# Performance work log

Measured on AMD Instinct MI355X. Metric: run time of the kernel, lower is better.

## Reference

```python
import jax, jax.numpy as jnp
from jax import lax

D_MODEL = 1024
BATCH = 4
SEQ = 8192
DEPTH = 1
DEC_BATCH = 16
DEC_SEQ = 32
PAST_LEN = 2048

CHUNK = 64
EPS = 1e-6
ROPE_BASE = 10000.0
H_RET = 4
W_RET = D_MODEL // 2
DH_RET = W_RET // H_RET
H_ML = 4
W_ML = D_MODEL // 2
DH_ML = W_ML // H_ML
CONV_W = 4
PEER_HEADS = 8
N_KEYS = 128
N_EXPERTS = N_KEYS * N_KEYS
PEER_TOPK = 16
PEER_DQ = 256
PEER_DQ_HALF = PEER_DQ // 2
PEER_BLOCK = 256
D_PLE = 256
N_IN = 4 * W_RET + 3 * W_ML + 2 * H_ML + 2 * D_MODEL


def rmsnorm(x, g):
    xf = x.astype(jnp.float32)
    y = xf * lax.rsqrt(jnp.mean(xf * xf, axis=-1, keepdims=True) + EPS)
    return (y * g.astype(jnp.float32)).astype(x.dtype)


def head_rmsnorm(y, g):
    B, T, H, d = y.shape
    y = y * lax.rsqrt(jnp.mean(y * y, axis=-1, keepdims=True) + EPS)
    return y.reshape(B, T, H * d) * g.astype(jnp.float32)


def rope(x, pos):
    half = x.shape[-1] // 2
    inv = ROPE_BASE ** (-jnp.arange(half, dtype=jnp.float32) / half)
    ang = pos.astype(jnp.float32)[:, None] * inv[None, :]
    cos = jnp.cos(ang)[None, :, None, :]
    sin = jnp.sin(ang)[None, :, None, :]
    x1, x2 = x[..., :half], x[..., half:]
    return jnp.concatenate([x1 * cos - x2 * sin, x1 * sin + x2 * cos], axis=-1)


def split_cols(z):
    sizes = (W_RET, W_RET, W_RET, W_RET, W_ML, W_ML, W_ML, H_ML, H_ML, D_MODEL, D_MODEL)
    out = []
    off = 0
    for s in sizes:
        out.append(z[..., off:off + s])
        off += s
    return out


def causal_conv(x, buf, w, b):
    T = x.shape[1]
    xp = jnp.concatenate([buf, x], axis=1)
    y = b + xp[:, 0:T] * w[0]
    for j in range(1, CONV_W):
        y = y + xp[:, j:j + T] * w[j]
    return y, xp[:, T:]


def retention_chunkwise(q, k, v, s0):
    B, T, H, dk = q.shape
    dv = v.shape[-1]
    L = min(CHUNK, T)
    nc = T // L
    to_c = lambda t: t.reshape(B, nc, L, H, t.shape[-1]).transpose(0, 3, 1, 2, 4)
    q, k, v = to_c(q), to_c(k), to_c(v)
    lg = jnp.log1p(-jnp.exp2(-5.0 - jnp.arange(H, dtype=jnp.float32)))
    idx = jnp.arange(L, dtype=jnp.float32)
    diff = idx[:, None] - idx[None, :]
    dmask = jnp.where(diff >= 0, jnp.exp(lg[:, None, None] * jnp.maximum(diff, 0.0)), 0.0)
    scores = jnp.einsum('bhcid,bhcsd->bhcis', q, k) * dmask[None, :, None]
    o = jnp.einsum('bhcis,bhcse->bhcie', scores, v)
    w_end = jnp.exp(lg[:, None] * (L - 1 - idx)[None, :])
    ds = jnp.einsum('bhcsd,bhcse->bhcde', k * w_end[None, :, None, :, None], v)
    g_chunk = jnp.exp(lg * L)[None, :, None, None]

    def step(s, ds_c):
        return g_chunk * s + ds_c, s

    s_fin, s_prev = lax.scan(step, s0, jnp.moveaxis(ds, 2, 0))
    s_prev = jnp.moveaxis(s_prev, 0, 2)
    w_read = jnp.exp(lg[:, None] * (idx + 1.0)[None, :])
    o = o + jnp.einsum('bhcid,bhcde->bhcie', q * w_read[None, :, None, :, None], s_prev)
    return o.transpose(0, 2, 3, 1, 4).reshape(B, T, H, dv), s_fin


def mlstm_chunkwise(q, k, v, ig, fg, c0, n0, m0):
    B, T, H, dk = q.shape
    L = min(CHUNK, T)
    nc = T // L
    to_c = lambda t: t.reshape(B, nc, L, H, t.shape[-1]).transpose(1, 0, 3, 2, 4)
    to_cg = lambda t: t.reshape(B, nc, L, H).transpose(1, 0, 3, 2)
    causal = jnp.tril(jnp.ones((L, L), dtype=bool))

    def step(carry, xs):
        c, n, m = carry
        qc, kc, vc, ic, lfc = xs
        F = jnp.cumsum(lfc, axis=-1)
        log_d = jnp.where(causal, ic[..., None, :] + F[..., :, None] - F[..., None, :], -jnp.inf)
        inter = m[..., None] + F
        m_t = jnp.maximum(inter, jnp.max(log_d, axis=-1))
        dw = jnp.exp(log_d - m_t[..., None])
        a = jnp.exp(inter - m_t)
        s = jnp.einsum('bhid,bhsd->bhis', qc, kc) * dw
        num = jnp.einsum('bhis,bhse->bhie', s, vc) + a[..., None] * jnp.einsum('bhid,bhde->bhie', qc, c)
        den = jnp.sum(s, axis=-1) + a * jnp.einsum('bhid,bhd->bhi', qc, n)
        hc = num / jnp.maximum(jnp.abs(den), jnp.exp(-m_t))[..., None]
        m_new = m_t[..., -1]
        w_end = jnp.exp(ic + F[..., -1:] - F - m_new[..., None])
        a_end = jnp.exp(m + F[..., -1] - m_new)
        kw = kc * w_end[..., None]
        c_new = a_end[..., None, None] * c + jnp.einsum('bhsd,bhse->bhde', kw, vc)
        n_new = a_end[..., None] * n + jnp.sum(kw, axis=-2)
        return (c_new, n_new, m_new), hc

    logf = jax.nn.log_sigmoid(fg)
    (c, n, m), h = lax.scan(step, (c0, n0, m0), (to_c(q), to_c(k), to_c(v), to_cg(ig), to_cg(logf)))
    h = h.transpose(1, 0, 3, 2, 4).reshape(B, T, H, -1)
    return h, c, n, m


def peer_ffn(h, w_pq, peer_keys, peer_u, peer_v):
    B, T, D = h.shape
    n = B * T
    nb = -(-n // PEER_BLOCK)
    flat = jnp.pad(h.reshape(n, D), ((0, nb * PEER_BLOCK - n), (0, 0)))

    def one_block(xb):
        q = (xb @ w_pq).reshape(PEER_BLOCK, PEER_HEADS, 2, PEER_DQ_HALF)
        s = jnp.einsum('tnhd,nhkd->tnhk', q, peer_keys).astype(jnp.float32)
        s1, i1 = lax.top_k(s[:, :, 0], PEER_TOPK)
        s2, i2 = lax.top_k(s[:, :, 1], PEER_TOPK)
        cand = (s1[..., :, None] + s2[..., None, :]).reshape(PEER_BLOCK, PEER_HEADS, PEER_TOPK * PEER_TOPK)
        sc, ci = lax.top_k(cand, PEER_TOPK)
        e = (jnp.take_along_axis(i1, ci // PEER_TOPK, axis=-1) * N_KEYS
             + jnp.take_along_axis(i2, ci % PEER_TOPK, axis=-1))
        g = jax.nn.softmax(sc, axis=-1)
        act = jax.nn.gelu(jnp.einsum('td,tnkd->tnk', xb, peer_u[e]).astype(jnp.float32), approximate=False)
        return jnp.einsum('tnk,tnkd->td', (g * act).astype(xb.dtype), peer_v[e])

    out = lax.map(one_block, flat.reshape(nb, PEER_BLOCK, D))
    return out.reshape(nb * PEER_BLOCK, D)[:n].reshape(B, T, D)


def hybrid_layer(x, p, pos, s_ret, c_ml, n_ml, m_ml, conv_buf,
                 g_mix, w_in, g_ret_gn, w_mq, w_mk, conv_w, conv_b, b_i, b_f, g_ml_gn, w_skip,
                 w_up_r, w_up_m, w_out, g_ffn, w_pq, peer_keys, peer_u, peer_v, g_ple, w_pg, w_ple):
    B, T, _ = x.shape
    f32 = jnp.float32
    dt = x.dtype
    h = rmsnorm(x, g_mix)
    z = h @ w_in
    q_r, k_r, v_r, gt_r, xm, v_m, o_m, i_m, f_m, gate_r, gate_m = split_cols(z)
    heads = lambda t, H: t.astype(f32).reshape(B, T, H, -1)
    q_r = rope(heads(q_r, H_RET), pos)
    k_r = rope(heads(k_r, H_RET), pos) * (DH_RET ** -0.5)
    o_ret, s_ret_new = retention_chunkwise(q_r, k_r, heads(v_r, H_RET), s_ret.astype(f32))
    y_r = jax.nn.silu(gt_r.astype(f32)) * head_rmsnorm(o_ret, g_ret_gn)
    xc, conv_new = causal_conv(xm, conv_buf.astype(dt), conv_w, conv_b)
    c = jax.nn.silu(xc.astype(f32))
    ch = c.reshape(B, T, H_ML, DH_ML)
    q_m = jnp.einsum('bthd,hde->bthe', ch, w_mq.astype(f32))
    k_m = jnp.einsum('bthd,hde->bthe', ch, w_mk.astype(f32)) * (DH_ML ** -0.5)
    ig = i_m.astype(f32) + b_i.astype(f32)
    fg = f_m.astype(f32) + b_f.astype(f32)
    h_m, c_new, n_new, m_new = mlstm_chunkwise(q_m, k_m, heads(v_m, H_ML), ig, fg,
                                               c_ml.astype(f32), n_ml.astype(f32), m_ml.astype(f32))
    y_m = jax.nn.sigmoid(o_m.astype(f32)) * (head_rmsnorm(h_m, g_ml_gn) + w_skip.astype(f32) * c)
    merged = (jax.nn.sigmoid(gate_r) * (y_r.astype(dt) @ w_up_r)
              + jax.nn.sigmoid(gate_m) * (y_m.astype(dt) @ w_up_m))
    x = x + merged @ w_out
    x = x + peer_ffn(rmsnorm(x, g_ffn), w_pq, peer_keys, peer_u, peer_v)
    x = x + (p @ w_ple) * jax.nn.sigmoid(rmsnorm(x, g_ple) @ w_pg)
    return x, s_ret_new, c_new, n_new, m_new, conv_new


def setup_inputs(seed: int = 0) -> dict:
    key = jax.random.key(seed)
    ks = jax.random.split(key, 32)
    f32 = jnp.float32
    nrm = lambda k, shape, scale: scale * jax.random.normal(k, shape, f32)
    gain = lambda k, shape: 1.0 + 0.05 * jax.random.normal(k, shape, f32)
    return {
        "x_prompt": nrm(ks[0], (BATCH, SEQ, D_MODEL), 1.0),
        "x_sample": nrm(ks[1], (DEC_BATCH, DEC_SEQ, D_MODEL), 1.0),
        "p_prompt": nrm(ks[2], (DEPTH, BATCH, SEQ, D_PLE), 1.0),
        "p_sample": nrm(ks[3], (DEPTH, DEC_BATCH, DEC_SEQ, D_PLE), 1.0),
        "state_ret": nrm(ks[4], (DEPTH, DEC_BATCH, H_RET, DH_RET, DH_RET), 0.5),
        "state_mlstm_C": nrm(ks[5], (DEPTH, DEC_BATCH, H_ML, DH_ML, DH_ML), 0.3),
        "state_mlstm_n": nrm(ks[6], (DEPTH, DEC_BATCH, H_ML, DH_ML), 0.3),
        "state_mlstm_m": nrm(ks[7], (DEPTH, DEC_BATCH, H_ML), 1.0),
        "state_conv": nrm(ks[8], (DEPTH, DEC_BATCH, CONV_W - 1, W_ML), 1.0),
        "g_mix": gain(ks[9], (DEPTH, D_MODEL)),
        "w_in": nrm(ks[10], (DEPTH, D_MODEL, N_IN), D_MODEL ** -0.5),
        "g_ret_gn": gain(ks[11], (DEPTH, W_RET)),
        "w_mq": nrm(ks[12], (DEPTH, H_ML, DH_ML, DH_ML), DH_ML ** -0.5),
        "w_mk": nrm(ks[13], (DEPTH, H_ML, DH_ML, DH_ML), DH_ML ** -0.5),
        "conv_w": nrm(ks[14], (DEPTH, CONV_W, W_ML), CONV_W ** -0.5),
        "conv_b": nrm(ks[15], (DEPTH, W_ML), 0.02),
        "b_i": nrm(ks[16], (DEPTH, H_ML), 0.1),
        "b_f": jnp.linspace(3.0, 6.0, H_ML, dtype=f32)[None, :] + nrm(ks[17], (DEPTH, H_ML), 0.1),
        "g_ml_gn": gain(ks[18], (DEPTH, W_ML)),
        "w_skip": gain(ks[19], (DEPTH, W_ML)),
        "w_up_r": nrm(ks[20], (DEPTH, W_RET, D_MODEL), W_RET ** -0.5),
        "w_up_m": nrm(ks[21], (DEPTH, W_ML, D_MODEL), W_ML ** -0.5),
        "w_out": nrm(ks[22], (DEPTH, D_MODEL, D_MODEL), D_MODEL ** -0.5),
        "g_ffn": gain(ks[23], (DEPTH, D_MODEL)),
        "w_pq": nrm(ks[24], (DEPTH, D_MODEL, PEER_HEADS * PEER_DQ), D_MODEL ** -0.5),
        "peer_keys": nrm(ks[25], (DEPTH, PEER_HEADS, 2, N_KEYS, PEER_DQ_HALF), PEER_DQ_HALF ** -0.5),
        "peer_u": nrm(ks[26], (DEPTH, N_EXPERTS, D_MODEL), D_MODEL ** -0.5),
        "peer_v": nrm(ks[27], (DEPTH, N_EXPERTS, D_MODEL), 0.1),
        "g_ple": gain(ks[28], (DEPTH, D_MODEL)),
        "w_pg": nrm(ks[29], (DEPTH, D_MODEL, D_MODEL), D_MODEL ** -0.5),
        "w_ple": nrm(ks[30], (DEPTH, D_PLE, D_MODEL), D_PLE ** -0.5),
        "g_final": gain(ks[31], (D_MODEL,)),
    }


def reference(x_prompt, x_sample, p_prompt, p_sample, state_ret, state_mlstm_C, state_mlstm_n,
# ... rest of the reference not shown
```

## Files before the change

### kernel.hip

```cpp
#include <hip/hip_runtime.h>
#include <hip/hip_cooperative_groups.h>
#include <cstdio>
namespace cg = cooperative_groups;

typedef unsigned short bfu;
typedef __attribute__((ext_vector_type(8))) short bf16x8;
typedef __attribute__((ext_vector_type(16))) float f32x16;

#define MT 33280
#define MP 32768
#define NTHREADS 256
#define EPS 1e-6f

struct Params {
  const float *xp, *xs, *pp, *ps, *st_ret, *st_C, *st_n, *st_m, *st_conv, *g_mix, *w_in, *g_ret_gn, *w_mq,
      *w_mk, *conv_w, *conv_b, *b_i, *b_f, *g_ml_gn, *w_skip, *w_up_r, *w_up_m, *w_out, *g_ffn, *w_pq,
      *peer_keys, *peer_u, *peer_v, *g_ple, *w_pg, *w_ple, *g_final;
  float* out;
  char* ws;
};

constexpr size_t O_WT_IN = 0;
constexpr size_t O_WT_UPR = O_WT_IN + 5632ull * 1024 * 2;
constexpr size_t O_WT_UPM = O_WT_UPR + 1024ull * 512 * 2;
// ... 623 lines not shown
  if (idx < 2048) {
    it.prompt = true; it.b = idx >> 9; it.h = (idx >> 7) & 3; it.c = idx & 127; it.row0 = it.b * 8192 + it.c * 64;
    it.L = 64; it.T = 8192; it.chunk = it.b * 128 + it.c; it.bh = it.b * 4 + it.h;
    it.vt_off = ((size_t)(it.bh * 128)) * 8192 + it.c * 64;
  } else {
    int si = idx - 2048; it.prompt = false; it.b = si >> 2; it.h = si & 3; it.c = 0; it.row0 = MP + it.b * 32;
    it.L = 32; it.T = 32; it.chunk = 512 + it.b; it.bh = it.b * 4 + it.h;
    it.vt_off = SB_T + ((size_t)(it.bh * 128)) * 32;
  }
  return it;
}
__device__ __forceinline__ bfu* ds_ptr(const Params& P, int mixer, int idx) {
  if (idx < 2048) return (bfu*)P.out + ((size_t)(mixer * 2048 + idx)) * 16384;
  return (bfu*)(P.ws + O_DSS) + ((size_t)(mixer * 64 + (idx - 2048))) * 16384;
}
__device__ __forceinline__ float ret_lg(int h) { return log1pf(-exp2f(-5.f - (float)h)); }

__device__ void phaseA_item(const Params& P, int mixer, int idx, char* smem) {
  const int tid = threadIdx.x, lane = tid & 63, w = tid >> 6, wm = w & 1, wn = w >> 1;
  Item it = decode_item(idx);
  bfu* sK = (bfu*)smem; bfu* sV = sK + 128 * 72;
  float* sw = (float*)(sV + 128 * 72);
  float* sm = sw + 64;
  const int L = it.L, h = it.h;
  const bfu* Ksrc = (const bfu*)(P.ws + SLOT(mixer == 0 ? 3 : 13)) + (size_t)it.row0 * 512 + h * 128;
  const bfu* Vsrc = (const bfu*)(P.ws + SLOT(mixer == 0 ? 4 : 7)) + it.vt_off;
  uint4 kreg[4], vreg[4];
#pragma unroll
  for (int i = 0; i < 4; ++i) {
    int id = tid + i * 256, s = id & 63, dc = (id >> 6) * 8;
    kreg[i] = make_uint4(0, 0, 0, 0);
    if (s < L) kreg[i] = *(const uint4*)(Ksrc + (size_t)s * 512 + dc);
    int e = id >> 3, sc = (id & 7) * 8;
    vreg[i] = make_uint4(0, 0, 0, 0);
    if (sc < L) vreg[i] = *(const uint4*)(Vsrc + (size_t)e * it.T + sc);
  }
  if (mixer == 0) {
    if (tid < 64) { float lg = ret_lg(h); sw[tid] = tid < L ? __expf(lg * (float)(L - 1 - tid)) : 0.f; }
  } else {
    const float* FL = (const float*)(P.ws + O_FL); const float* UC = (const float*)(P.ws + O_UC);
    float mc = ((const float*)(P.ws + O_MCS))[idx];
    float Ml = fmaxf(mc, UC[it.chunk * 4 + h]);
    if (tid < 64) sw[tid] = tid < L ? __expf(((const float*)(P.ws + O_UQ))[(size_t)(it.row0 + tid) * 4 + h] - Ml) : 0.f;
    if (tid == 0) {
      ((float*)(P.ws + O_AEND))[idx] = __expf(mc - Ml);
      if (!it.prompt) P.out[OO_MS + it.bh] = FL[it.chunk * 4 + h] + Ml;
      else if (it.c == 127) P.out[OO_MP + it.bh] = FL[it.chunk * 4 + h] + Ml;
    }
  }
  __syncthreads();
#pragma unroll
  for (int i = 0; i < 4; ++i) {
    int id = tid + i * 256, s = id & 63, dc = (id >> 6) * 8;
    uint4 v = kreg[i];
    float ww = sw[s];
    unsigned vv[4] = {v.x, v.y, v.z, v.w};
#pragma unroll
    for (int j = 0; j < 4; ++j) {
      sK[(dc + 2 * j) * 72 + s] = f2bf(bf2f(vv[j] & 0xffff) * ww);
      sK[(dc + 2 * j + 1) * 72 + s] = f2bf(bf2f(vv[j] >> 16) * ww);
    }
  }
#pragma unroll
  for (int i = 0; i < 4; ++i) {
    int id = tid + i * 256, e = id >> 3, sc = (id & 7) * 8;
    *(uint4*)(sV + e * 72 + sc) = vreg[i];
  }
  __syncthreads();
  f32x16 acc[2][2]; zero_acc(acc);
#pragma unroll
  for (int ks = 0; ks < 4; ++ks) {
    bf16x8 af[2], bfr[2];
#pragma unroll
    for (int mi = 0; mi < 2; ++mi)
      af[mi] = *(const bf16x8*)(sK + (wm * 64 + mi * 32 + (lane & 31)) * 72 + ks * 16 + (lane >> 5) * 8);
#pragma unroll
    for (int ni = 0; ni < 2; ++ni)
      bfr[ni] = *(const bf16x8*)(sV + (wn * 32 + ni * 64 + (lane & 31)) * 72 + ks * 16 + (lane >> 5) * 8);
#pragma unroll
    for (int mi = 0; mi < 2; ++mi)
#pragma unroll
      for (int ni = 0; ni < 2; ++ni)
        acc[mi][ni] = __builtin_amdgcn_mfma_f32_32x32x16_bf16(af[mi], bfr[ni], acc[mi][ni], 0, 0, 0);
  }
  bfu* dS = ds_ptr(P, mixer, idx);
  EPI_BEGIN
#pragma unroll
    for (int ni = 0; ni < 2; ++ni) {
      int e = cl + ni * 64;
      uint2 o; o.x = pack2(acc[mi][ni][q * 4 + 0], acc[mi][ni][q * 4 + 1]); o.y = pack2(acc[mi][ni][q * 4 + 2], acc[mi][ni][q * 4 + 3]);
      *(uint2*)(dS + e * 128 + r0) = o;
    }
  EPI_END
  if (mixer == 1 && tid < 128) {
    float s = 0.f;
#pragma unroll
    for (int j = 0; j < 8; ++j) { float f[8]; unpack8(*(const uint4*)(sK + tid * 72 + j * 8), f);
#pragma unroll
      for (int k = 0; k < 8; ++k) s += f[k]; }
    ((float*)(P.ws + O_DN))[(size_t)idx * 128 + tid] = s;
  }
  __syncthreads();
}

__device__ void phase_scan(const Params& P) {
  const int gtid = blockIdx.x * NTHREADS + threadIdx.x, gstride = gridDim.x * NTHREADS;
  const float* AE = (const float*)(P.ws + O_AEND);
  for (int i = gtid; i < 131072; i += gstride) {
    int mixer = i >> 16, bh = (i >> 12) & 15, eo = (i & 4095) * 4;
    int h = bh & 3;
    float gch = __expf(ret_lg(h) * 64.f);
    float st[4];
#pragma unroll
    for (int j = 0; j < 4; ++j) st[j] = 0.f;
    bfu* base = (bfu*)P.out + ((size_t)(mixer * 2048 + bh * 128)) * 16384 + eo;
    for (int c = 0; c < 128; c += 8) {
      uint2 v[8];
#pragma unroll
      for (int k = 0; k < 8; ++k) v[k] = *(const uint2*)(base + (size_t)(c + k) * 16384);
#pragma unroll
      for (int k = 0; k < 8; ++k) {
        float dec = mixer == 0 ? gch : AE[bh * 128 + c + k];
        float d0 = bf2f(v[k].x & 0xffff), d1 = bf2f(v[k].x >> 16), d2 = bf2f(v[k].y & 0xffff), d3 = bf2f(v[k].y >> 16);
        uint2 o; o.x = pack2(st[0], st[1]); o.y = pack2(st[2], st[3]);
        *(uint2*)(base + (size_t)(c + k) * 16384) = o;
        st[0] = dec * st[0] + d0; st[1] = dec * st[1] + d1; st[2] = dec * st[2] + d2; st[3] = dec * st[3] + d3;
      }
    }
    float* o = P.out + (mixer == 0 ? OO_RETP : OO_CP) + (size_t)bh * 16384;
    int e = eo >> 7, d0i = eo & 127;
#pragma unroll
    for (int j = 0; j < 4; ++j) o[(d0i + j) * 128 + e] = st[j];
  }
  for (int i = gtid; i < 2 * 64 * 2048; i += gstride) {
    int mixer = i >> 17, bh = (i >> 11) & 63, eo = (i & 2047) * 8;
    int h = bh & 3;
    int e = eo >> 7, d0 = eo & 127;
    const float* s0 = (mixer == 0 ? P.st_ret : P.st_C) + (size_t)bh * 16384;
    float st[8];
#pragma unroll
    for (int j = 0; j < 8; ++j) st[j] = s0[(d0 + j) * 128 + e];
    bfu* p = (bfu*)(P.ws + O_DSS) + ((size_t)(mixer * 64 + bh)) * 16384 + eo;
    float d[8]; unpack8(*(const uint4*)p, d);
    *(uint4*)p = pack8(st);
    float dec = mixer == 0 ? __expf(ret_lg(h) * 32.f) : AE[2048 + bh];
    float* o = P.out + (mixer == 0 ? OO_RETS : OO_CS) + (size_t)bh * 16384;
#pragma unroll
    for (int j = 0; j < 8; ++j) o[(d0 + j) * 128 + e] = dec * st[j] + d[j];
  }
  float* DN = (float*)(P.ws + O_DN);
  for (int i = gtid; i < 16 * 128; i += gstride) {
    int bh = i >> 7, d = i & 127;
    float n = 0.f;
    for (int c = 0; c < 128; ++c) {
      size_t o = (size_t)(bh * 128 + c) * 128 + d;
      float v = DN[o]; DN[o] = n; n = AE[bh * 128 + c] * n + v;
    }
    P.out[OO_NP + i] = n;
  }
  for (int i = gtid; i < 64 * 128; i += gstride) {
    int bh = i >> 7, d = i & 127;
    size_t o = (size_t)(2048 + bh) * 128 + d;
    float n0 = P.st_n[i]; float v = DN[o]; DN[o] = n0;
    P.out[OO_NS + i] = AE[2048 + bh] * n0 + v;
  }
}

__device__ void phaseC_item(const Params& P, int mixer, int idx, char* smem) {
  const int tid = threadIdx.x, lane = tid & 63, w = tid >> 6;
  Item it = decode_item(idx);
  const int L = it.L, h = it.h;
  bfu* sQ = (bfu*)smem;
  bfu* sKV = sQ + 64 * 136;
  bfu* sP = sKV + 128 * 72;
  bfu* sS = sP + 64 * 72;
  float* sO = (float*)sS;
  float* sRow = (float*)(sS + 128 * 136);
  const bfu* Qsrc = (const bfu*)(P.ws + SLOT(mixer == 0 ? 2 : 1)) + (size_t)it.row0 * 512 + h * 128;
  const bfu* Ksrc = (const bfu*)(P.ws + SLOT(mixer == 0 ? 3 : 13)) + (size_t)it.row0 * 512 + h * 128;
  const bfu* Vsrc = (const bfu*)(P.ws + SLOT(mixer == 0 ? 4 : 7)) + it.vt_off;
  const bfu* Ssrc = ds_ptr(P, mixer, idx);
  const float lg = ret_lg(h);
  uint4 vpre[4];
#pragma unroll
  for (int i = 0; i < 4; ++i) {
    int id = tid + i * 256, e = id >> 3, sc = (id & 7) * 8;
    vpre[i] = make_uint4(0, 0, 0, 0);
    if (sc < L) vpre[i] = *(const uint4*)(Vsrc + (size_t)e * it.T + sc);
  }
#pragma unroll
  for (int i = 0; i < 4; ++i) {
    int id = tid + i * 256, s = id >> 4, dc = (id & 15) * 8;
    uint4 vq = make_uint4(0, 0, 0, 0), vk = vq;
    if (s < L) { vq = *(const uint4*)(Qsrc + (size_t)s * 512 + dc); vk = *(const uint4*)(Ksrc + (size_t)s * 512 + dc); }
    *(uint4*)(sQ + s * 136 + dc) = vq;
    *(uint4*)(sKV + s * 136 + dc) = vk;
  }
#pragma unroll
  for (int i = 0; i < 8; ++i) {
    int id = tid + i * 256, e = id >> 4, dc = (id & 15) * 8;
    *(uint4*)(sS + e * 136 + dc) = *(const uint4*)(Ssrc + e * 128 + dc);
  }
  if (tid < 64) {
    int i = tid;
    if (mixer == 0) {
      sRow[128 + i] = __expf(lg * (float)(i + 1));
    } else {
      float mc = ((const float*)(P.ws + O_MCS))[idx];
      size_t gi = (size_t)(it.row0 + i) * 4 + h;
      bool valid = i < L;
      float u = valid ? ((const float*)(P.ws + O_UQ))[gi] : -INFINITY;
      float M = valid ? fmaxf(mc, ((const float*)(P.ws + O_CMQ))[gi]) : 0.f;
      float F = valid ? ((const float*)(P.ws + O_FQ))[gi] : 0.f;
      sRow[i] = u; sRow[64 + i] = M; sRow[128 + i] = valid ? __expf(mc - M) : 0.f;
      sRow[256 + i] = __expf(-(F + M));
    }
  }
  __syncthreads();
  {
    const int mi = w & 1, ni = w >> 1;
    f32x16 acc;
#pragma unroll
    for (int i = 0; i < 16; ++i) acc[i] = 0.f;
#pragma unroll 2
    for (int ks = 0; ks < 8; ++ks) {
      bf16x8 af = *(const bf16x8*)(sQ + (mi * 32 + (lane & 31)) * 136 + ks * 16 + (lane >> 5) * 8);
      bf16x8 bfr = *(const bf16x8*)(sKV + (ni * 32 + (lane & 31)) * 136 + ks * 16 + (lane >> 5) * 8);
      acc = __builtin_amdgcn_mfma_f32_32x32x16_bf16(af, bfr, acc, 0, 0, 0);
    }
    const int s = ni * 32 + (lane & 31);
    float us = mixer ? sRow[s] : 0.f;
#pragma unroll
    for (int reg = 0; reg < 16; ++reg) {
      int i = mi * 32 + (reg & 3) + 8 * (reg >> 2) + 4 * (lane >> 5);
      float wgt;
      if (mixer == 0) wgt = (s <= i) ? __expf(lg * (float)(i - s)) : 0.f;
      else wgt = (s <= i && i < L) ? __expf(us - sRow[64 + i]) : 0.f;
      sP[i * 72 + s] = f2bf(acc[reg] * wgt);
    }
  }
  __syncthreads();
#pragma unroll
  for (int i = 0; i < 4; ++i) {
    int id = tid + i * 256, e = id >> 3, sc = (id & 7) * 8;
    *(uint4*)(sKV + e * 72 + sc) = vpre[i];
  }
  __syncthreads();
  f32x16 acc1[2], acc2[2];
  const int mi = w & 1, nj = w >> 1;
#pragma unroll
  for (int t = 0; t < 2; ++t)
#pragma unroll
    for (int i = 0; i < 16; ++i) { acc1[t][i] = 0.f; acc2[t][i] = 0.f; }
#pragma unroll 2
  for (int ks = 0; ks < 4; ++ks) {
    bf16x8 af = *(const bf16x8*)(sP + (mi * 32 + (lane & 31)) * 72 + ks * 16 + (lane >> 5) * 8);
#pragma unroll
    for (int t = 0; t < 2; ++t) {
      bf16x8 bfr = *(const bf16x8*)(sKV + (nj * 64 + t * 32 + (lane & 31)) * 72 + ks * 16 + (lane >> 5) * 8);
      acc1[t] = __builtin_amdgcn_mfma_f32_32x32x16_bf16(af, bfr, acc1[t], 0, 0, 0);
    }
  }
#pragma unroll 2
  for (int ks = 0; ks < 8; ++ks) {
    bf16x8 af = *(const bf16x8*)(sQ + (mi * 32 + (lane & 31)) * 136 + ks * 16 + (lane >> 5) * 8);
#pragma unroll
    for (int t = 0; t < 2; ++t) {
      bf16x8 bfr = *(const bf16x8*)(sS + (nj * 64 + t * 32 + (lane & 31)) * 136 + ks * 16 + (lane >> 5) * 8);
      acc2[t] = __builtin_amdgcn_mfma_f32_32x32x16_bf16(af, bfr, acc2[t], 0, 0, 0);
    }
  }
  if (mixer == 1) {
    int i = tid >> 2, part = tid & 3;
    const float* nprev = (const float*)(P.ws + O_DN) + (size_t)idx * 128;
    float dl = 0.f, qn = 0.f;
#pragma unroll 4
    for (int s = part * 16; s < part * 16 + 16; ++s) dl += bf2f(sP[i * 72 + s]);
#pragma unroll 4
    for (int d = part * 32; d < part * 32 + 32; ++d) qn += bf2f(sQ[i * 136 + d]) * nprev[d];
    dl += __shfl_xor(dl, 1); dl += __shfl_xor(dl, 2);
    qn += __shfl_xor(qn, 1); qn += __shfl_xor(qn, 2);
    if (part == 0) {
      float den = dl + sRow[128 + i] * qn;
      sRow[192 + i] = 1.f / fmaxf(fabsf(den), sRow[256 + i]);
    }
  }
  __syncthreads();
#pragma unroll
  for (int t = 0; t < 2; ++t) {
    int e = nj * 64 + t * 32 + (lane & 31);
#pragma unroll
    for (int reg = 0; reg < 16; ++reg) {
      int i = mi * 32 + (reg & 3) + 8 * (reg >> 2) + 4 * (lane >> 5);
      float o = acc1[t][reg] + sRow[128 + i] * acc2[t][reg];
      if (mixer == 1) o *= sRow[192 + i];
      sO[i * 132 + e] = o;
    }
  }
  __syncthreads();
  {
    int i = tid >> 2, part = tid & 3;
    float ss = 0.f;
#pragma unroll 4
    for (int e = part * 32; e < part * 32 + 32; ++e) { float v = sO[i * 132 + e]; ss += v * v; }
    ss += __shfl_xor(ss, 1); ss += __shfl_xor(ss, 2);
    float rstd = rsqrtf(ss * (1.f / 128.f) + EPS);
    if (i < L) {
      size_t ro = (size_t)(it.row0 + i) * 512 + h * 128 + part * 32;
      const float* so = sO + i * 132 + part * 32;
      if (mixer == 0) {
        bfu* y = (bfu*)(P.ws + SLOT(5)) + ro;
        const float* g = P.g_ret_gn + h * 128 + part * 32;
        uint4 gv[4];
#pragma unroll
        for (int k = 0; k < 4; ++k) gv[k] = *(const uint4*)(y + k * 8);
#pragma unroll
        for (int k = 0; k < 4; ++k) {
          float gt[8], o[8];
          unpack8(gv[k], gt);
#pragma unroll
          for (int j = 0; j < 8; ++j) o[j] = gt[j] * sigmoidf_(gt[j]) * so[k * 8 + j] * rstd * g[k * 8 + j];
          *(uint4*)(y + k * 8) = pack8(o);
        }
      } else {
        bfu* y = (bfu*)(P.ws + SLOT(8)) + ro;
        const bfu* cc = (const bfu*)(P.ws + SLOT(0)) + ro;
        const float* g = P.g_ml_gn + h * 128 + part * 32;
        const float* ws = P.w_skip + h * 128 + part * 32;
        uint4 gv[4], cv[4];
#pragma unroll
        for (int k = 0; k < 4; ++k) { gv[k] = *(const uint4*)(y + k * 8); cv[k] = *(const uint4*)(cc + k * 8); }
#pragma unroll
        for (int k = 0; k < 4; ++k) {
          float gt[8], c8[8], o[8];
          unpack8(gv[k], gt); unpack8(cv[k], c8);
#pragma unroll
          for (int j = 0; j < 8; ++j) o[j] = sigmoidf_(gt[j]) * (so[k * 8 + j] * rstd * g[k * 8 + j] + ws[k * 8 + j] * c8[j]);
          *(uint4*)(y + k * 8) = pack8(o);
        }
      }
    }
  }
  __syncthreads();
}

__device__ void phase_merge(const Params& P, char* smem) {
  bfu* sA = (bfu*)smem; bfu* sB = sA + 128 * 72;
  const bfu* yr = (const bfu*)(P.ws + SLOT(5)); const bfu* ym = (const bfu*)(P.ws + SLOT(8));
  const bfu* gr = (const bfu*)(P.ws + SLOT(9)); const bfu* gm = (const bfu*)(P.ws + SLOT(11));
  bfu* mg = (bfu*)(P.ws + SLOT(6));
  for (int t = blockIdx.x; t < 260 * 8; t += gridDim.x) {
    int mt, nt; tile_map(t, 260, 8, mt, nt);
    f32x16 acc[2][2]; zero_acc(acc);
    bfu* sT = (bfu*)smem;
    const size_t tbase = (size_t)mt * 128 * 1024 + nt * 128;
    uint4 t1[8];
    gemm_acc(acc, yr + (size_t)mt * 128 * 512, 512, (const bfu*)(P.ws + O_WT_UPR) + (size_t)nt * 128 * 512, 512, 512, sA, sB);
    __syncthreads();
    stage_rm(sT, acc, 1.f);
    __syncthreads();
#pragma unroll
    for (int i = 0; i < 8; ++i) {
      int id = threadIdx.x + i * 256, row = id >> 4, c8 = (id & 15) * 8;
      float a[8], g[8];
      unpack8(*(const uint4*)(sT + row * ST_LD + c8), a);
      unpack8(*(const uint4*)(gr + tbase + (size_t)row * 1024 + c8), g);
#pragma unroll
      for (int j = 0; j < 8; ++j) a[j] *= sigmoidf_(g[j]);
      t1[i] = pack8(a);
    }
    zero_acc(acc);
    gemm_acc(acc, ym + (size_t)mt * 128 * 512, 512, (const bfu*)(P.ws + O_WT_UPM) + (size_t)nt * 128 * 512, 512, 512, sA, sB);
    __syncthreads();
    stage_rm(sT, acc, 1.f);
    __syncthreads();
#pragma unroll
    for (int i = 0; i < 8; ++i) {
      int id = threadIdx.x + i * 256, row = id >> 4, c8 = (id & 15) * 8;
      float a[8], g[8], t[8];
      unpack8(*(const uint4*)(sT + row * ST_LD + c8), a);
      unpack8(*(const uint4*)(gm + tbase + (size_t)row * 1024 + c8), g);
      unpack8(t1[i], t);
#pragma unroll
      for (int j = 0; j < 8; ++j) a[j] = t[j] + a[j] * sigmoidf_(g[j]);
      *(uint4*)(mg + tbase + (size_t)row * 1024 + c8) = pack8(a);
    }
  }
}

__device__ void phase_outproj(const Params& P, char* smem) {
  bfu* sA = (bfu*)smem; bfu* sB = sA + 128 * 72;
  const bfu* mg = (const bfu*)(P.ws + SLOT(6));
  for (int t = blockIdx.x; t < 260 * 8; t += gridDim.x) {
    int mt, nt; tile_map(t, 260, 8, mt, nt);
    f32x16 acc[2][2]; zero_acc(acc);
    gemm_acc(acc, mg + (size_t)mt * 128 * 1024, 1024, (const bfu*)(P.ws + O_WT_OUT) + (size_t)nt * 128 * 1024, 1024, 1024, sA, sB);
    float* sT32 = (float*)smem;
    __syncthreads();
    {
      EPI_BEGIN
#pragma unroll
        for (int j = 0; j < 4; ++j) {
          sT32[(r0 + j) * ST32_LD + cl] = acc[mi][0][q * 4 + j];
          sT32[(r0 + j) * ST32_LD + cl + 64] = acc[mi][1][q * 4 + j];
        }
      EPI_END
    }
    __syncthreads();
#pragma unroll
    for (int i = 0; i < 16; ++i) {
      int id = threadIdx.x + i * 256, row = id >> 5, c4 = (id & 31) * 4;
      int r = mt * 128 + row;
      float4 a = *(const float4*)(sT32 + row * ST32_LD + c4);
      float4 x = *(const float4*)(xrow(P, r) + nt * 128 + c4);
      *(float4*)(P.out + (size_t)r * 1024 + nt * 128 + c4) = make_float4(x.x + a.x, x.y + a.y, x.z + a.z, x.w + a.w);
    }
  }
}

__device__ void phase_norm_rows(const Params& P, const float* g, bfu* dst) {
  const int lane = threadIdx.x & 63, w = threadIdx.x >> 6;
  for (int r = blockIdx.x * 4 + w; r < MT; r += gridDim.x * 4) {
    const float* xr = P.out + (size_t)r * 1024;
    float4 v[4]; float ss = 0.f;
#pragma unroll
    for (int i = 0; i < 4; ++i) {
      v[i] = *(const float4*)(xr + i * 256 + lane * 4);
      ss += v[i].x * v[i].x + v[i].y * v[i].y + v[i].z * v[i].z + v[i].w * v[i].w;
    }
    ss = wave_sum(ss);
    float rstd = rsqrtf(ss * (1.f / 1024.f) + EPS);
#pragma unroll
    for (int i = 0; i < 4; ++i) {
      float4 gg = *(const float4*)(g + i * 256 + lane * 4);
      uint2 o; o.x = pack2(v[i].x * rstd * gg.x, v[i].y * rstd * gg.y); o.y = pack2(v[i].z * rstd * gg.z, v[i].w * rstd * gg.w);
      *(uint2*)(dst + (size_t)r * 1024 + i * 256 + lane * 4) = o;
    }
  }
}

__device__ void phase_pq(const Params& P, char* smem) {
  bfu* sA = (bfu*)smem; bfu* sB = sA + 128 * 72;
  const bfu* hq = (const bfu*)(P.ws + SLOT(0));
  bfu* qb = (bfu*)(P.ws + SLOT(9));
  for (int t = blockIdx.x; t < 260 * 16; t += gridDim.x) {
    int mt, nt; tile_map(t, 260, 16, mt, nt);
    f32x16 acc[2][2]; zero_acc(acc);
    gemm_acc(acc, hq + (size_t)mt * 128 * 1024, 1024, (const bfu*)(P.ws + O_WT_PQ) + (size_t)nt * 128 * 1024, 1024, 1024, sA, sB);
    bfu* sT = (bfu*)smem;
    __syncthreads();
    stage_rm(sT, acc, 1.f);
    __syncthreads();
    copyout_bf16(sT, qb + (size_t)mt * 128 * 2048 + nt * 128, 2048);
  }
}


template <bool DESC> __device__ __forceinline__ void cex(float& a, float& b) {
  float mx = fmaxf(a, b), mn = fminf(a, b);
  a = DESC ? mx : mn; b = DESC ? mn : mx;
}
template <int B, bool DESC> __device__ __forceinline__ void bmerge16(float (&v)[64]) {
#pragma unroll
  for (int j = 8; j > 0; j >>= 1)
#pragma unroll
    for (int i = 0; i < 16; ++i) { int l = i ^ j; if (l > i) cex<DESC>(v[B + i], v[B + l]); }
}
template <int B, bool DESC> __device__ __forceinline__ void bsort16(float (&v)[64]) {
#pragma unroll
  for (int k = 2; k <= 16; k <<= 1)
#pragma unroll
    for (int j = k >> 1; j > 0; j >>= 1)
#pragma unroll
      for (int i = 0; i < 16; ++i) {
        int l = i ^ j;
        if (l > i) {
          bool up = ((i & k) == 0) || (k == 16);
          if (up == true) { if (DESC) cex<true>(v[B + i], v[B + l]); else cex<false>(v[B + i], v[B + l]); }
          else { if (DESC) cex<false>(v[B + i], v[B + l]); else cex<true>(v[B + i], v[B + l]); }
        }
      }
}
__device__ __forceinline__ float pair_max(float v) {
  auto r = __builtin_amdgcn_permlane32_swap(__float_as_int(v), __float_as_int(v), false, false);
  return fmaxf(__int_as_float(r[0]), __int_as_float(r[1]));
}
__device__ void phase_topk(const Params& P, char* smem) {
  const int tid = threadIdx.x, lane = tid & 63, w = tid >> 6, r32 = lane & 31, hh = lane >> 5;
  unsigned* sL = (unsigned*)smem + w * 1664;
  unsigned* sW = sL + 32 * 33;
  const bfu* qb = (const bfu*)(P.ws + SLOT(9));
  const bfu* keys = (const bfu*)(P.ws + O_KEYS);
  int* ids = (int*)(P.ws + SLOT(4));
  float* gw = (float*)(P.ws + SLOT(13));
  for (int item = blockIdx.x * 4 + w; item < 1040 * 8; item += gridDim.x * 4) {
    const int tg = item >> 3, n = item & 7, rowb = tg * 32;
#pragma unroll 1
    for (int half = 0; half < 2; ++half) {
      f32x16 acc[4];
#pragma unroll
      for (int c = 0; c < 4; ++c)
#pragma unroll
        for (int i = 0; i < 16; ++i) acc[c][i] = 0.f;
      const bfu* kp = keys + (size_t)((n * 2 + half) * 128 + r32) * 128 + hh * 8;
      const bfu* qp = qb + (size_t)(rowb + r32) * 2048 + n * 256 + half * 128 + hh * 8;
#pragma unroll
      for (int ks = 0; ks < 8; ++ks) {
        bf16x8 bfr = *(const bf16x8*)(qp + ks * 16);
#pragma unroll
        for (int c = 0; c < 4; ++c) {
          bf16x8 af = *(const bf16x8*)(kp + (size_t)c * 32 * 128 + ks * 16);
          acc[c] = __builtin_amdgcn_mfma_f32_32x32x16_bf16(af, bfr, acc[c], 0, 0, 0);
        }
      }
      float kk[64];
#pragma unroll
      for (int c = 0; c < 4; ++c)
#pragma unroll
        for (int reg = 0; reg < 16; ++reg) {
          unsigned kidx = c * 32 + (reg & 3) + 8 * (reg >> 2) + 4 * hh;
          kk[c * 16 + reg] = __uint_as_float((__float_as_uint(acc[c][reg]) & ~127u) | kidx);
        }
      bsort16<0, true>(kk); bsort16<16, false>(kk); bsort16<32, false>(kk); bsort16<48, true>(kk);
#pragma unroll
      for (int i = 0; i < 16; ++i) { kk[i] = fmaxf(kk[i], kk[16 + i]); kk[32 + i] = fmaxf(kk[32 + i], kk[48 + i]); }
      bmerge16<0, true>(kk); bmerge16<32, false>(kk);
#pragma unroll
      for (int i = 0; i < 16; ++i) kk[i] = fmaxf(kk[i], kk[32 + i]);
      bmerge16<0, true>(kk);
      {
        float lo[16], hi[16];
#pragma unroll
        for (int i = 0; i < 16; ++i) {
          auto r = __builtin_amdgcn_permlane32_swap(__float_as_int(kk[i]), __float_as_int(kk[i]), false, false);
          lo[i] = __int_as_float(r[0]); hi[i] = __int_as_float(r[1]);
        }
#pragma unroll
        for (int i = 0; i < 16; ++i) kk[i] = fmaxf(lo[i], hi[15 - i]);
      }
      bmerge16<0, true>(kk);
      if (hh == 0) {
#pragma unroll
        for (int p = 0; p < 16; ++p) sL[r32 * 33 + half * 16 + p] = __float_as_uint(kk[p]);
      }
    }
    __builtin_amdgcn_fence(__ATOMIC_RELEASE, "workgroup");
    __builtin_amdgcn_wave_barrier();
    __builtin_amdgcn_fence(__ATOMIC_ACQUIRE, "workgroup");
    float x[4], y[16];
    {
      const unsigned* lx = sL + r32 * 33 + (hh ? 16 : 0);
      const unsigned* ly = sL + r32 * 33 + (hh ? 0 : 16);
#pragma unroll
      for (int i = 0; i < 4; ++i) x[i] = __uint_as_float(lx[i] & ~127u);
#pragma unroll
      for (int j = 0; j < 16; ++j) y[j] = __uint_as_float(ly[j] & ~127u);
    }
    float cd[25];
#define CAND(t, i, j) { float sv = x[i] + y[j]; unsigned code = hh ? ((j) << 4 | (i)) : ((i) << 4 | (j)); \
      cd[t] = __uint_as_float((__float_as_uint(sv) & ~255u) | code); }
    CAND(0, 0, 1) CAND(1, 0, 2) CAND(2, 0, 3) CAND(3, 0, 4) CAND(4, 0, 5) CAND(5, 0, 6) CAND(6, 0, 7) CAND(7, 0, 8)
    CAND(8, 0, 9) CAND(9, 0, 10) CAND(10, 0, 11) CAND(11, 0, 12) CAND(12, 0, 13) CAND(13, 0, 14) CAND(14, 0, 15)
    CAND(15, 1, 2) CAND(16, 1, 3) CAND(17, 1, 4) CAND(18, 1, 5) CAND(19, 1, 6) CAND(20, 1, 7) CAND(21, 2, 3) CAND(22, 2, 4)
    {
      float d0 = hh ? x[2] + y[2] : x[0] + y[0];
      float d1 = hh ? x[3] + y[3] : x[1] + y[1];
      unsigned c0 = hh ? 0x22u : 0x00u, c1 = hh ? 0x33u : 0x11u;
      cd[23] = __uint_as_float((__float_as_uint(d0) & ~255u) | c0);
      cd[24] = __uint_as_float((__float_as_uint(d1) & ~255u) | c1);
    }
    {
      float cv[64];
#pragma unroll
      for (int t = 0; t < 25; ++t) cv[t] = cd[t];
#pragma unroll
      for (int t = 25; t < 32; ++t) cv[t] = -INFINITY;
      bsort16<0, true>(cv); bsort16<16, false>(cv);
#pragma unroll
      for (int i = 0; i < 16; ++i) cv[i] = fmaxf(cv[i], cv[16 + i]);
      bmerge16<0, true>(cv);
      {
        float lo[16], hi[16];
#pragma unroll
        for (int i = 0; i < 16; ++i) {
          auto r = __builtin_amdgcn_permlane32_swap(__float_as_int(cv[i]), __float_as_int(cv[i]), false, false);
          lo[i] = __int_as_float(r[0]); hi[i] = __int_as_float(r[1]);
        }
#pragma unroll
        for (int i = 0; i < 16; ++i) cv[i] = fmaxf(lo[i], hi[15 - i]);
      }
      bmerge16<0, true>(cv);
      if (hh == 0) {
#pragma unroll
        for (int p = 0; p < 16; ++p) sW[r32 * 17 + p] = __float_as_uint(cv[p]);
      }
    }
    __builtin_amdgcn_fence(__ATOMIC_RELEASE, "workgroup");
    __builtin_amdgcn_wave_barrier();
    __builtin_amdgcn_fence(__ATOMIC_ACQUIRE, "workgroup");
    {
      const unsigned* la = sL + r32 * 33;
      unsigned c0 = sW[r32 * 17] & 255u;
      float scmax = __uint_as_float(la[c0 >> 4] & ~127u) + __uint_as_float(la[16 + (c0 & 15)] & ~127u);
      float ex[8]; int ee[8]; float sum = 0.f;
#pragma unroll
      for (int k = 0; k < 8; ++k) {
        unsigned code = sW[r32 * 17 + hh * 8 + k] & 255u;
        unsigned ka = la[code >> 4], kb = la[16 + (code & 15)];
        float sc = __uint_as_float(ka & ~127u) + __uint_as_float(kb & ~127u);
        ex[k] = __expf(sc - scmax);
        ee[k] = (int)((ka & 127u) * 128u + (kb & 127u));
        sum += ex[k];
      }
      sum += __shfl_xor(sum, 32);
      float inv = 1.f / sum;
      size_t o = (size_t)(rowb + r32) * 128 + n * 16 + hh * 8;
      *(int4*)(ids + o) = make_int4(ee[0], ee[1], ee[2], ee[3]);
      *(int4*)(ids + o + 4) = make_int4(ee[4], ee[5], ee[6], ee[7]);
      *(float4*)(gw + o) = make_float4(ex[0] * inv, ex[1] * inv, ex[2] * inv, ex[3] * inv);
      *(float4*)(gw + o + 4) = make_float4(ex[4] * inv, ex[5] * inv, ex[6] * inv, ex[7] * inv);
    }
    __builtin_amdgcn_wave_barrier();
  }
}

typedef float f2v __attribute__((ext_vector_type(2)));
#define U8_SCALE 512.f
#define V8_SCALE 128.f
__device__ void convert_fp8(const float* __restrict__ src, unsigned char* __restrict__ dst, size_t n16, float scale,
                            int gtid, int gstride) {
  for (size_t i = gtid; i < n16; i += gstride) {
    unsigned w[4];
#pragma unroll
    for (int k = 0; k < 4; ++k) {
      float4 a = *(const float4*)(src + i * 16 + k * 4);
      float v0 = fminf(fmaxf(a.x * scale, -448.f), 448.f), v1 = fminf(fmaxf(a.y * scale, -448.f), 448.f);
      float v2 = fminf(fmaxf(a.z * scale, -448.f), 448.f), v3 = fminf(fmaxf(a.w * scale, -448.f), 448.f);
      int t = 0;
      t = __builtin_amdgcn_cvt_pk_fp8_f32(v0, v1, t, false);
      t = __builtin_amdgcn_cvt_pk_fp8_f32(v2, v3, t, true);
      w[k] = (unsigned)t;
    }
    *(uint4*)(dst + i * 16) = make_uint4(w[0], w[1], w[2], w[3]);
  }
}
__device__ __forceinline__ float dot16_fp8(uint4 u, const f2v* x2) {
  f2v acc = __builtin_amdgcn_cvt_pk_f32_fp8((int)u.x, false) * x2[0];
  acc += __builtin_amdgcn_cvt_pk_f32_fp8((int)u.x, true) * x2[1];
  acc += __builtin_amdgcn_cvt_pk_f32_fp8((int)u.y, false) * x2[2];
  acc += __builtin_amdgcn_cvt_pk_f32_fp8((int)u.y, true) * x2[3];
  acc += __builtin_amdgcn_cvt_pk_f32_fp8((int)u.z, false) * x2[4];
  acc += __builtin_amdgcn_cvt_pk_f32_fp8((int)u.z, true) * x2[5];
  acc += __builtin_amdgcn_cvt_pk_f32_fp8((int)u.w, false) * x2[6];
  acc += __builtin_amdgcn_cvt_pk_f32_fp8((int)u.w, true) * x2[7];
  return acc.x + acc.y;
}
__device__ __forceinline__ void axpy16_fp8(f2v* o2, float cf, uint4 v) {
  f2v c = {cf, cf};
  o2[0] += c * __builtin_amdgcn_cvt_pk_f32_fp8((int)v.x, false);
  o2[1] += c * __builtin_amdgcn_cvt_pk_f32_fp8((int)v.x, true);
  o2[2] += c * __builtin_amdgcn_cvt_pk_f32_fp8((int)v.y, false);
  o2[3] += c * __builtin_amdgcn_cvt_pk_f32_fp8((int)v.y, true);
  o2[4] += c * __builtin_amdgcn_cvt_pk_f32_fp8((int)v.z, false);
  o2[5] += c * __builtin_amdgcn_cvt_pk_f32_fp8((int)v.z, true);
  o2[6] += c * __builtin_amdgcn_cvt_pk_f32_fp8((int)v.w, false);
  o2[7] += c * __builtin_amdgcn_cvt_pk_f32_fp8((int)v.w, true);
}
#define PEER_LOAD(u, v, b)                                                                   \
  _Pragma("unroll") for (int k = 0; k < 8; ++k) {                                            \
    int j = (b) * 8 + k;                                                                     \
    int e = __builtin_amdgcn_readlane((b) < 8 ? id0 : id1, j & 63);                          \
    u[k] = *(const uint4*)(U8 + (size_t)e * 1024 + lane * 16);                               \
    v[k] = *(const uint4*)(V8 + (size_t)e * 1024 + lane * 16);                               \
  }
#define PEER_COMP(u, v, b)                                                                   \
  _Pragma("unroll") for (int hf = 0; hf < 2; ++hf) {                                         \
    float s = reduce4(dot16_fp8(u[hf * 4 + 0], x2), dot16_fp8(u[hf * 4 + 1], x2),           \
                      dot16_fp8(u[hf * 4 + 2], x2), dot16_fp8(u[hf * 4 + 3], x2)) * (1.f / U8_SCALE); \
    float act = 0.5f * s * (1.f + erff(s * 0.7071067811865475f));                            \
    float gsel = __shfl((b) < 8 ? g0 : g1, ((b) * 8 + hf * 4 + (lane >> 4)) & 63);           \
    float cfv = act * gsel * (1.f / V8_SCALE);                                               \
    axpy16_fp8(o2, __int_as_float(__builtin_amdgcn_readlane(__float_as_int(cfv), 0)), v[hf * 4 + 0]);  \
    axpy16_fp8(o2, __int_as_float(__builtin_amdgcn_readlane(__float_as_int(cfv), 16)), v[hf * 4 + 1]); \
    axpy16_fp8(o2, __int_as_float(__builtin_amdgcn_readlane(__float_as_int(cfv), 32)), v[hf * 4 + 2]); \
    axpy16_fp8(o2, __int_as_float(__builtin_amdgcn_readlane(__float_as_int(cfv), 48)), v[hf * 4 + 3]); \
  }
__device__ void phase_peer(const Params& P) {
  const int lane = threadIdx.x & 63, w = threadIdx.x >> 6;
  bfu* hq = (bfu*)(P.ws + SLOT(0));
  const unsigned char* U8 = (const unsigned char*)(P.ws + SLOT(2));
  const unsigned char* V8 = (const unsigned char*)(P.ws + SLOT(3));
  const int* ids = (const int*)(P.ws + SLOT(4));
  const float* gw = (const float*)(P.ws + SLOT(13));
  bfu* pbf = (bfu*)(P.ws + SLOT(6));
  for (int r = blockIdx.x * 4 + w; r < MT; r += gridDim.x * 4) {
    f2v x2[8], o2[8];
    {
      uint4 v0 = *(const uint4*)(hq + (size_t)r * 1024 + lane * 16);
      uint4 v1 = *(const uint4*)(hq + (size_t)r * 1024 + lane * 16 + 8);
      float xf[16];
      unpack8(v0, xf); unpack8(v1, xf + 8);
#pragma unroll
      for (int j = 0; j < 8; ++j) { x2[j].x = xf[2 * j]; x2[j].y = xf[2 * j + 1]; o2[j].x = 0.f; o2[j].y = 0.f; }
    }
    int id0 = ids[(size_t)r * 128 + lane], id1 = ids[(size_t)r * 128 + 64 + lane];
    float g0 = gw[(size_t)r * 128 + lane], g1 = gw[(size_t)r * 128 + 64 + lane];
    uint4 uA[8], vA[8], uB[8], vB[8];
    PEER_LOAD(uA, vA, 0)
    for (int b = 0; b < 16; b += 2) {
      PEER_LOAD(uB, vB, b + 1)
      PEER_COMP(uA, vA, b)
      if (b + 2 < 16) { PEER_LOAD(uA, vA, b + 2) }
      PEER_COMP(uB, vB, b + 1)
    }
    float* xr = P.out + (size_t)r * 1024 + lane * 16;
    float x3[16];
    float ss = 0.f;
#pragma unroll
    for (int k = 0; k < 4; ++k) {
      float4 a = *(const float4*)(xr + k * 4);
      x3[k * 4 + 0] = a.x + o2[k * 2].x; x3[k * 4 + 1] = a.y + o2[k * 2].y;
      x3[k * 4 + 2] = a.z + o2[k * 2 + 1].x; x3[k * 4 + 3] = a.w + o2[k * 2 + 1].y;
      *(float4*)(xr + k * 4) = make_float4(x3[k * 4], x3[k * 4 + 1], x3[k * 4 + 2], x3[k * 4 + 3]);
    }
#pragma unroll
    for (int j = 0; j < 16; ++j) ss += x3[j] * x3[j];
    ss = wave_sum(ss);
    float rstd = rsqrtf(ss * (1.f / 1024.f) + EPS);
    float hv[16];
#pragma unroll
    for (int k = 0; k < 4; ++k) {
      float4 ga = *(const float4*)(P.g_ple + lane * 16 + k * 4);
      hv[k * 4] = x3[k * 4] * rstd * ga.x; hv[k * 4 + 1] = x3[k * 4 + 1] * rstd * ga.y;
      hv[k * 4 + 2] = x3[k * 4 + 2] * rstd * ga.z; hv[k * 4 + 3] = x3[k * 4 + 3] * rstd * ga.w;
    }
    *(uint4*)(hq + (size_t)r * 1024 + lane * 16) = pack8(hv);
    *(uint4*)(hq + (size_t)r * 1024 + lane * 16 + 8) = pack8(hv + 8);
    {
      const float* pr = r < MP ? P.pp + (size_t)r * 256 : P.ps + (size_t)(r - MP) * 256;
      float4 a = *(const float4*)(pr + lane * 4);
      uint2 ov; ov.x = pack2(a.x, a.y); ov.y = pack2(a.z, a.w);
      *(uint2*)(pbf + (size_t)r * 256 + lane * 4) = ov;
    }
  }
}

__device__ void phase_ple(const Params& P, char* smem) {
  bfu* sA = (bfu*)smem; bfu* sB = sA + 128 * 72;
  const bfu* hg = (const bfu*)(P.ws + SLOT(0));
  const bfu* pbf = (const bfu*)(P.ws + SLOT(6));
  for (int t = blockIdx.x; t < 260 * 8; t += gridDim.x) {
    int mt, nt; tile_map(t, 260, 8, mt, nt);
    f32x16 acc[2][2]; zero_acc(acc);
    bfu* sT = (bfu*)smem; float* sT32 = (float*)smem;
    uint2 pg[16];
    gemm_acc(acc, hg + (size_t)mt * 128 * 1024, 1024, (const bfu*)(P.ws + O_WT_PG) + (size_t)nt * 128 * 1024, 1024, 1024, sA, sB);
    __syncthreads();
    {
      EPI_BEGIN
#pragma unroll
        for (int j = 0; j < 4; ++j) {
          sT[(r0 + j) * ST_LD + cl] = f2bf(sigmoidf_(acc[mi][0][q * 4 + j]));
          sT[(r0 + j) * ST_LD + cl + 64] = f2bf(sigmoidf_(acc[mi][1][q * 4 + j]));
        }
      EPI_END
    }
    __syncthreads();
#pragma unroll
    for (int i = 0; i < 16; ++i) {
      int id = threadIdx.x + i * 256, row = id >> 5, c4 = (id & 31) * 4;
      pg[i] = *(const uint2*)(sT + row * ST_LD + c4);
    }
    zero_acc(acc);
    gemm_acc(acc, pbf + (size_t)mt * 128 * 256, 256, (const bfu*)(P.ws + O_WT_PLE) + (size_t)nt * 128 * 256, 256, 256, sA, sB);
    __syncthreads();
    {
      EPI_BEGIN
#pragma unroll
        for (int j = 0; j < 4; ++j) {
          sT32[(r0 + j) * ST32_LD + cl] = acc[mi][0][q * 4 + j];
          sT32[(r0 + j) * ST32_LD + cl + 64] = acc[mi][1][q * 4 + j];
        }
      EPI_END
    }
    __syncthreads();
#pragma unroll
    for (int i = 0; i < 16; ++i) {
      int id = threadIdx.x + i * 256, row = id >> 5, c4 = (id & 31) * 4;
      float4 a = *(const float4*)(sT32 + row * ST32_LD + c4);
      float* op = P.out + (size_t)(mt * 128 + row) * 1024 + nt * 128 + c4;
      float4 x = *(const float4*)op;
      float g0 = bf2f(pg[i].x & 0xffff), g1 = bf2f(pg[i].x >> 16), g2 = bf2f(pg[i].y & 0xffff), g3 = bf2f(pg[i].y >> 16);
      *(float4*)op = make_float4(x.x + a.x * g0, x.y + a.y * g1, x.z + a.z * g2, x.w + a.w * g3);
    }
  }
}

__device__ void phase_final(const Params& P) {
  const int lane = threadIdx.x & 63, w = threadIdx.x >> 6;
  for (int r = blockIdx.x * 4 + w; r < MT; r += gridDim.x * 4) {
    float* xr = P.out + (size_t)r * 1024;
    float4 v[4]; float ss = 0.f;
#pragma unroll
    for (int i = 0; i < 4; ++i) {
      v[i] = *(const float4*)(xr + i * 256 + lane * 4);
      ss += v[i].x * v[i].x + v[i].y * v[i].y + v[i].z * v[i].z + v[i].w * v[i].w;
    }
    ss = wave_sum(ss);
    float rstd = rsqrtf(ss * (1.f / 1024.f) + EPS);
#pragma unroll
    for (int i = 0; i < 4; ++i) {
      float4 gg = *(const float4*)(P.g_final + i * 256 + lane * 4);
      *(float4*)(xr + i * 256 + lane * 4) = make_float4(v[i].x * rstd * gg.x, v[i].y * rstd * gg.y, v[i].z * rstd * gg.z, v[i].w * rstd * gg.w);
    }
  }
}

__global__ void __launch_bounds__(NTHREADS, 2) fwd_megakernel(Params P) {
  extern __shared__ __attribute__((aligned(16))) char smem[];
  cg::grid_group grid = cg::this_grid();
  __shared__ uint4 xb_words;
  if (threadIdx.x == 0) xb_words = make_uint4(0u, 0u, 0u, 0u);
  __syncthreads();
  XcdBarrier xb = xcd_barrier_post((unsigned*)(P.ws + O_BAR), (volatile LAS unsigned*)&xb_words);
  if (P.out == nullptr) grid.sync();
  const int gtid = blockIdx.x * NTHREADS + threadIdx.x, gstride = gridDim.x * NTHREADS;
  phase_prep(P, smem);
  xcd_barrier(xb);
  phase_gemm1(P, smem);
  xcd_barrier(xb);
  phase_conv(P);
  gate_scan(P);
  xcd_barrier(xb);
  m_fold(P);
  phase_mqk(P, smem);
  xcd_barrier(xb);
  for (int t = blockIdx.x; t < 4224; t += gridDim.x) phaseA_item(P, t / 2112, t % 2112, smem);
  xcd_barrier(xb);
  phase_scan(P);
  xcd_barrier(xb);
  for (int t = blockIdx.x; t < 4224; t += gridDim.x) phaseC_item(P, t / 2112, t % 2112, smem);
  xcd_barrier(xb);
  phase_merge(P, smem);
  xcd_barrier(xb);
  phase_outproj(P, smem);
  xcd_barrier(xb);
  phase_norm_rows(P, P.g_ffn, (bfu*)(P.ws + SLOT(0)));
  convert_fp8(P.peer_u, (unsigned char*)(P.ws + SLOT(2)), 16384ull * 1024 / 16, U8_SCALE, gtid, gstride);
  convert_fp8(P.peer_v, (unsigned char*)(P.ws + SLOT(3)), 16384ull * 1024 / 16, V8_SCALE, gtid, gstride);
  xcd_barrier(xb);
  phase_pq(P, smem);
  xcd_barrier(xb);
  phase_topk(P, smem);
  xcd_barrier(xb);
  phase_peer(P);
  xcd_barrier(xb);
  phase_ple(P, smem);
  xcd_barrier(xb);
  phase_final(P);
}

extern "C" void kernel_launch(void* const* d_in, const int* in_sizes, int n_in, void* d_out, int out_size,
                              void* d_ws, size_t ws_size, hipStream_t stream) {
  static int grid_blocks = 0;
  if (!grid_blocks) {
    hipFuncSetAttribute((const void*)fwd_megakernel, hipFuncAttributeMaxDynamicSharedMemorySize, SMEM_BYTES);
    int dev = 0, cus = 0, per_cu = 0;
    hipGetDevice(&dev);
    hipDeviceGetAttribute(&cus, hipDeviceAttributeMultiprocessorCount, dev);
    hipOccupancyMaxActiveBlocksPerMultiprocessor(&per_cu, fwd_megakernel, NTHREADS, SMEM_BYTES);
    if (per_cu > 2) per_cu = 2;
    if (per_cu < 1) per_cu = 1;
    grid_blocks = cus * per_cu;
  }
  Params p{};
  const float** pf = (const float**)&p;
  for (int i = 0; i < 32; ++i) pf[i] = (const float*)d_in[i];
  p.out = (float*)d_out;
  p.ws = (char*)d_ws;
  hipMemsetAsync((char*)d_ws + O_BAR, 0, XCD_BAR_WORDS * 4, stream);
  void* args[] = {&p};
  hipError_t e = hipLaunchCooperativeKernel((void*)fwd_megakernel, dim3(grid_blocks), dim3(NTHREADS), args, SMEM_BYTES, stream);
  if (e != hipSuccess) fprintf(stderr, "cooperative launch failed: %s (grid %d)\n", hipGetErrorString(e), grid_blocks);
}
```

Measured before the change: 3.026 ms.

## Fold FFN RMSNorm into outproj epilogue and defer rstd to consumers

```diff
diff --git a/kernel.hip b/kernel.hip
--- a/kernel.hip
+++ b/kernel.hip
@@ -799,9 +799,12 @@
   for (int i = gtid; i < 16 * 128; i += gstride) {
     int bh = i >> 7, d = i & 127;
     float n = 0.f;
-    for (int c = 0; c < 128; ++c) {
-      size_t o = (size_t)(bh * 128 + c) * 128 + d;
-      float v = DN[o]; DN[o] = n; n = AE[bh * 128 + c] * n + v;
+    for (int c0 = 0; c0 < 128; c0 += 16) {
+      float v[16], ae[16];
+#pragma unroll
+      for (int k = 0; k < 16; ++k) { v[k] = DN[(size_t)(bh * 128 + c0 + k) * 128 + d]; ae[k] = AE[bh * 128 + c0 + k]; }
+#pragma unroll
+      for (int k = 0; k < 16; ++k) { DN[(size_t)(bh * 128 + c0 + k) * 128 + d] = n; n = ae[k] * n + v[k]; }
     }
     P.out[OO_NP + i] = n;
   }
@@ -1060,7 +1063,15 @@
       int r = mt * 128 + row;
       float4 a = *(const float4*)(sT32 + row * ST32_LD + c4);
       float4 x = *(const float4*)(xrow(P, r) + nt * 128 + c4);
-      *(float4*)(P.out + (size_t)r * 1024 + nt * 128 + c4) = make_float4(x.x + a.x, x.y + a.y, x.z + a.z, x.w + a.w);
+      float4 o = make_float4(x.x + a.x, x.y + a.y, x.z + a.z, x.w + a.w);
+      *(float4*)(P.out + (size_t)r * 1024 + nt * 128 + c4) = o;
+      float4 g = *(const float4*)(P.g_ffn + nt * 128 + c4);
+      uint2 hv; hv.x = pack2(o.x * g.x, o.y * g.y); hv.y = pack2(o.z * g.z, o.w * g.w);
+      *(uint2*)((bfu*)(P.ws + SLOT(0)) + (size_t)r * 1024 + nt * 128 + c4) = hv;
+      float ss = o.x * o.x + o.y * o.y + o.z * o.z + o.w * o.w;
+      ss = dpp_ror_add(ss, 8); ss = dpp_ror_add(ss, 4); ss = dpp_ror_add(ss, 2); ss = dpp_ror_add(ss, 1);
+      ss += __shfl_xor(ss, 16);
+      if ((threadIdx.x & 31) == 0) ((float*)(P.ws + O_GPRE))[(size_t)r * 8 + nt] = ss;
     }
   }
 }
@@ -1093,10 +1104,25 @@
   for (int t = blockIdx.x; t < 260 * 16; t += gridDim.x) {
     int mt, nt; tile_map(t, 260, 16, mt, nt);
     f32x16 acc[2][2]; zero_acc(acc);
+    float* sRstd = (float*)(smem + 66048);
+    if (threadIdx.x < 128) {
+      const float* pp = (const float*)(P.ws + O_GPRE) + (size_t)(mt * 128 + threadIdx.x) * 8;
+      float4 p0 = *(const float4*)pp, p1 = *(const float4*)(pp + 4);
+      sRstd[threadIdx.x] = rsqrtf((p0.x + p0.y + p0.z + p0.w + p1.x + p1.y + p1.z + p1.w) * (1.f / 1024.f) + EPS);
+    }
     gemm_acc(acc, hq + (size_t)mt * 128 * 1024, 1024, (const bfu*)(P.ws + O_WT_PQ) + (size_t)nt * 128 * 1024, 1024, 1024, sA, sB);
     bfu* sT = (bfu*)smem;
     __syncthreads();
-    stage_rm(sT, acc, 1.f);
+    {
+      EPI_BEGIN
+#pragma unroll
+        for (int j = 0; j < 4; ++j) {
+          const float rs = sRstd[r0 + j];
+          sT[(r0 + j) * ST_LD + cl] = f2bf(acc[mi][0][q * 4 + j] * rs);
+          sT[(r0 + j) * ST_LD + cl + 64] = f2bf(acc[mi][1][q * 4 + j] * rs);
+        }
+      EPI_END
+    }
     __syncthreads();
     copyout_bf16(sT, qb + (size_t)mt * 128 * 2048 + nt * 128, 2048);
   }
@@ -1323,7 +1349,7 @@
 #define PEER_COMP(u, v, b)                                                                   \
   _Pragma("unroll") for (int hf = 0; hf < 2; ++hf) {                                         \
     float s = reduce4(dot16_fp8(u[hf * 4 + 0], x2), dot16_fp8(u[hf * 4 + 1], x2),           \
-                      dot16_fp8(u[hf * 4 + 2], x2), dot16_fp8(u[hf * 4 + 3], x2)) * (1.f / U8_SCALE); \
+                      dot16_fp8(u[hf * 4 + 2], x2), dot16_fp8(u[hf * 4 + 3], x2)) * xr_rstd; \
     float act = 0.5f * s * (1.f + erff(s * 0.7071067811865475f));                            \
     float gsel = __shfl((b) < 8 ? g0 : g1, ((b) * 8 + hf * 4 + (lane >> 4)) & 63);           \
     float cfv = act * gsel * (1.f / V8_SCALE);                                               \
@@ -1352,6 +1378,12 @@
     }
     int id0 = ids[(size_t)r * 128 + lane], id1 = ids[(size_t)r * 128 + 64 + lane];
     float g0 = gw[(size_t)r * 128 + lane], g1 = gw[(size_t)r * 128 + 64 + lane];
+    float xr_rstd;
+    {
+      const float* pp = (const float*)(P.ws + O_GPRE) + (size_t)r * 8;
+      float4 p0 = *(const float4*)pp, p1 = *(const float4*)(pp + 4);
+      xr_rstd = rsqrtf((p0.x + p0.y + p0.z + p0.w + p1.x + p1.y + p1.z + p1.w) * (1.f / 1024.f) + EPS) * (1.f / U8_SCALE);
+    }
     uint4 uA[8], vA[8], uB[8], vB[8];
     PEER_LOAD(uA, vA, 0)
     for (int b = 0; b < 16; b += 2) {
@@ -1489,12 +1521,16 @@
   for (int t = blockIdx.x; t < 4224; t += gridDim.x) phaseC_item(P, t / 2112, t % 2112, smem);
   xcd_barrier(xb);
   phase_merge(P, smem);
+  {
+    const int extra = 2080 % (int)gridDim.x;
+    if ((int)blockIdx.x >= extra) {
+      const int cg_tid = ((int)blockIdx.x - extra) * NTHREADS + threadIdx.x, cg_str = ((int)gridDim.x - extra) * NTHREADS;
+      convert_fp8(P.peer_u, (unsigned char*)(P.ws + SLOT(2)), 16384ull * 1024 / 16, U8_SCALE, cg_tid, cg_str);
+      convert_fp8(P.peer_v, (unsigned char*)(P.ws + SLOT(3)), 16384ull * 1024 / 16, V8_SCALE, cg_tid, cg_str);
+    }
+  }
   xcd_barrier(xb);
   phase_outproj(P, smem);
-  xcd_barrier(xb);
-  phase_norm_rows(P, P.g_ffn, (bfu*)(P.ws + SLOT(0)));
-  convert_fp8(P.peer_u, (unsigned char*)(P.ws + SLOT(2)), 16384ull * 1024 / 16, U8_SCALE, gtid, gstride);
-  convert_fp8(P.peer_v, (unsigned char*)(P.ws + SLOT(3)), 16384ull * 1024 / 16, V8_SCALE, gtid, gstride);
   xcd_barrier(xb);
   phase_pq(P, smem);
   xcd_barrier(xb);
```

Measured after the change: 2.999 ms. No clear change (-0.9%).
